# Optimization experiments

Measured on AMD Instinct MI355X. Metric: run time of the kernel, lower is better.

Reference implementation:

```python
import math
import jax, jax.numpy as jnp
from jax import lax
import numpy as np

D_MODEL = 1024
BATCH = 4
SEQ = 8192
DEPTH = 1
DEC_BATCH = 32
DEC_SEQ = 16
PAST_LEN = 1024

CHUNK = 64
N_BAND_CHUNKS = 8
HEAD_DIM = 64
A_HEADS = 4
A_WIDTH = A_HEADS * HEAD_DIM
REL_CLIP = 128
B_HEADS = 4
B_VDIM = 2 * HEAD_DIM
B_QK_WIDTH = B_HEADS * 2 * HEAD_DIM
B_WIDTH = B_HEADS * B_VDIM
M_HEADS = 4
M_WIDTH = M_HEADS * HEAD_DIM
N_MEM = 256
MIX_WIDTH = A_WIDTH + B_WIDTH + M_WIDTH
PROJ_WIDTHS = (A_WIDTH, A_WIDTH, A_WIDTH, B_QK_WIDTH, B_QK_WIDTH, B_WIDTH, M_WIDTH, MIX_WIDTH)
PROJ_TOTAL = sum(PROJ_WIDTHS)
PROJ_SPLITS = tuple(int(s) for s in np.cumsum(PROJ_WIDTHS)[:-1])
ROPE_THETA = 10000.0
Q_BLOCK = 128
DEEPNORM_ALPHA = (2.0 * DEPTH) ** 0.25
DEEPNORM_BETA = (8.0 * DEPTH) ** -0.25
LN_EPS = 1e-5
RMS_EPS = 1e-5
NEG_INF = -1e30


def layer_norm(x, g, b):
    xf = x.astype(jnp.float32)
    mu = jnp.mean(xf, -1, keepdims=True)
    var = jnp.mean(jnp.square(xf - mu), -1, keepdims=True)
    return ((xf - mu) * lax.rsqrt(var + LN_EPS) * g.astype(jnp.float32) + b.astype(jnp.float32)).astype(x.dtype)


def rope(x, pos):
    half = x.shape[-1] // 2
    inv = ROPE_THETA ** (-jnp.arange(half, dtype=jnp.float32) / half)
    ang = pos.astype(jnp.float32)[:, None] * inv[None, :]
    shape = (pos.shape[0],) + (1,) * (x.ndim - 3) + (half,)
    cos = jnp.cos(ang).reshape(shape)
    sin = jnp.sin(ang).reshape(shape)
    x1 = x[..., :half].astype(jnp.float32)
    x2 = x[..., half:].astype(jnp.float32)
    return jnp.concatenate([x1 * cos - x2 * sin, x2 * cos + x1 * sin], -1).astype(x.dtype)


def split_projection(x, w_in, pos):
    Bt, S, _ = x.shape
    h = jnp.einsum('bsd,de->bse', x, w_in)
    a_q, a_k, a_v, b_q, b_k, b_v, m_q, gate = jnp.split(h, PROJ_SPLITS, axis=-1)
    a_q = a_q.reshape(Bt, S, A_HEADS, HEAD_DIM)
    a_k = a_k.reshape(Bt, S, A_HEADS, HEAD_DIM)
    a_v = a_v.reshape(Bt, S, A_HEADS, HEAD_DIM)
    b_q = rope(b_q.reshape(Bt, S, B_HEADS, 2, HEAD_DIM), pos)
    b_k = rope(b_k.reshape(Bt, S, B_HEADS, 2, HEAD_DIM), pos)
    b_v = b_v.reshape(Bt, S, B_HEADS, B_VDIM)
    m_q = m_q.reshape(Bt, S, M_HEADS, HEAD_DIM)
    return a_q, a_k, a_v, b_q, b_k, b_v, m_q, gate


def rel_position_bias(table, dist):
    return table[:, jnp.clip(dist, -REL_CLIP, REL_CLIP) + REL_CLIP].astype(jnp.float32)


def band_attention_prompt(q, k, v, rel_bias):
    Bt, S, H, d = q.shape
    nc = S // CHUNK
    nb = N_BAND_CHUNKS + 1
    pad = ((0, 0), (N_BAND_CHUNKS, 0), (0, 0), (0, 0), (0, 0))
    kc = jnp.pad(k.reshape(Bt, nc, CHUNK, H, d), pad)
    vc = jnp.pad(v.reshape(Bt, nc, CHUNK, H, d), pad)
    k_band = jnp.concatenate([kc[:, j:j + nc] for j in range(nb)], axis=2)
    v_band = jnp.concatenate([vc[:, j:j + nc] for j in range(nb)], axis=2)
    qc = q.reshape(Bt, nc, CHUNK, H, d)
    s = jnp.einsum('bcqhd,bckhd->bchqk', qc, k_band).astype(jnp.float32) * (d ** -0.5)
    qi = jnp.arange(CHUNK)
    ki = jnp.arange(nb * CHUNK)
    dist = qi[:, None] + N_BAND_CHUNKS * CHUNK - ki[None, :]
    s = s + rel_position_bias(rel_bias, dist)[None, None]
    valid = (jnp.arange(nc)[:, None] + ki[None, :] // CHUNK) >= N_BAND_CHUNKS
    s = jnp.where(valid[None, :, None, None, :], s, NEG_INF)
    p = jax.nn.softmax(s, axis=-1)
    o = jnp.einsum('bchqk,bckhd->bcqhd', p.astype(v.dtype), v_band)
    return o.reshape(Bt, S, H, d)


def band_attention_sample(q, k_new, v_new, k_cache, v_cache, rel_bias):
    T = q.shape[1]
    R = k_cache.shape[1]
    k = jnp.concatenate([k_cache, k_new], axis=1)
    v = jnp.concatenate([v_cache, v_new], axis=1)
    s = jnp.einsum('bqhd,bkhd->bhqk', q, k).astype(jnp.float32) * (q.shape[-1] ** -0.5)
    dist = jnp.arange(T)[:, None] + R - jnp.arange(R + T)[None, :]
    s = s + rel_position_bias(rel_bias, dist)[None]
    p = jax.nn.softmax(s, axis=-1)
    return jnp.einsum('bhqk,bkhd->bqhd', p.astype(v.dtype), v)


def diff_lambda_value(lp, lambda_init):
    lpf = lp.astype(jnp.float32)
    return jnp.exp(jnp.sum(lpf[0] * lpf[1])) - jnp.exp(jnp.sum(lpf[2] * lpf[3])) + lambda_init


def diff_core(q, k, v, lam, mask):
    s = jnp.einsum('bqhmd,bkhmd->bhmqk', q, k).astype(jnp.float32) * (q.shape[-1] ** -0.5)
    if mask is not None:
        s = jnp.where(mask, s, NEG_INF)
    p = jax.nn.softmax(s, axis=-1)
    w = p[:, :, 0] - lam * p[:, :, 1]
    return jnp.einsum('bhqk,bkhe->bqhe', w.astype(v.dtype), v)


def diff_attention_prompt(q, k, v, lam):
    Bt, S, H, _, d = q.shape
    nblk = S // Q_BLOCK
    qb = jnp.moveaxis(q.reshape(Bt, nblk, Q_BLOCK, H, 2, d), 1, 0)
    k_chunk = jnp.arange(S) // CHUNK

    def block(args):
        qi, i = args
        q_chunk = (i * Q_BLOCK + jnp.arange(Q_BLOCK)) // CHUNK
        mask = k_chunk[None, :] <= q_chunk[:, None]
        return diff_core(qi, k, v, lam, mask)

    out = lax.map(block, (qb, jnp.arange(nblk)))
    return jnp.moveaxis(out, 0, 1).reshape(Bt, S, H, v.shape[-1])


def diff_post(o, g, lambda_init):
    of = o.astype(jnp.float32)
    of = of * lax.rsqrt(jnp.mean(of * of, -1, keepdims=True) + RMS_EPS) * g.astype(jnp.float32) * (1.0 - lambda_init)
    return of.astype(o.dtype)


def memory_kv(mem, w_mem_kv):
    Bt, N, _ = mem.shape
    kv = jnp.einsum('bnd,de->bne', mem, w_mem_kv)
    mk, mv = jnp.split(kv, 2, axis=-1)
    return mk.reshape(Bt, N, M_HEADS, HEAD_DIM), mv.reshape(Bt, N, M_HEADS, HEAD_DIM)


def memory_attention(q, mk, mv):
    s = jnp.einsum('bqhd,bkhd->bhqk', q, mk).astype(jnp.float32) * (q.shape[-1] ** -0.5)
    p = jax.nn.softmax(s, axis=-1)
    return jnp.einsum('bhqk,bkhd->bqhd', p.astype(mv.dtype), mv)


def merge_output(x, o_a, o_b, o_m, gate, w_out, g, b):
    Bt, S, _ = x.shape
    mixed = jnp.concatenate([o_a.reshape(Bt, S, A_WIDTH), o_b.reshape(Bt, S, B_WIDTH), o_m.reshape(Bt, S, M_WIDTH)], -1)
    y = jnp.einsum('bse,ed->bsd', mixed * jax.nn.silu(gate), w_out)
    return layer_norm(DEEPNORM_ALPHA * x + y, g, b)


def setup_inputs(seed: int = 0) -> dict:
    key = jax.random.key(seed)
    ks = jax.random.split(key, 18)
    a_rows = min(N_BAND_CHUNKS * CHUNK, PAST_LEN)
    nrm = jax.random.normal
    return {
        'x_prompt': nrm(ks[0], (BATCH, SEQ, D_MODEL), jnp.float32),
        'x_sample': nrm(ks[1], (DEC_BATCH, DEC_SEQ, D_MODEL), jnp.float32),
        'cache_a_k': nrm(ks[2], (DEPTH, DEC_BATCH, a_rows, A_HEADS, HEAD_DIM), jnp.float32),
        'cache_a_v': nrm(ks[3], (DEPTH, DEC_BATCH, a_rows, A_HEADS, HEAD_DIM), jnp.float32),
        'cache_b_k': nrm(ks[4], (DEPTH, DEC_BATCH, PAST_LEN, B_HEADS, 2, HEAD_DIM), jnp.float32),
        'cache_b_v': nrm(ks[5], (DEPTH, DEC_BATCH, PAST_LEN, B_HEADS, B_VDIM), jnp.float32),
        'cache_mem_k': nrm(ks[6], (DEPTH, DEC_BATCH, N_MEM, M_HEADS, HEAD_DIM), jnp.float32),
        'cache_mem_v': nrm(ks[7], (DEPTH, DEC_BATCH, N_MEM, M_HEADS, HEAD_DIM), jnp.float32),
        'mem_prompt': nrm(ks[8], (BATCH, N_MEM, D_MODEL), jnp.float32),
        'w_in': nrm(ks[9], (DEPTH, D_MODEL, PROJ_TOTAL), jnp.float32) * D_MODEL ** -0.5,
        'w_mem_kv': nrm(ks[10], (DEPTH, D_MODEL, 2 * M_WIDTH), jnp.float32) * D_MODEL ** -0.5,
        'a_rel_bias': nrm(ks[11], (DEPTH, A_HEADS, 2 * REL_CLIP + 1), jnp.float32) * 0.5,
        'diff_lambda': nrm(ks[12], (DEPTH, 4, HEAD_DIM), jnp.float32) * 0.1,
        'diff_subln_g': 1.0 + 0.05 * nrm(ks[13], (DEPTH, B_VDIM), jnp.float32),
        'w_out': nrm(ks[14], (DEPTH, MIX_WIDTH, D_MODEL), jnp.float32) * (MIX_WIDTH ** -0.5) * DEEPNORM_BETA,
        'ln_g': 1.0 + 0.05 * nrm(ks[15], (DEPTH, D_MODEL), jnp.float32),
        'ln_b': 0.05 * nrm(ks[16], (DEPTH, D_MODEL), jnp.float32),
    }


def reference(x_prompt, x_sample, cache_a_k, cache_a_v, cache_b_k, cache_b_v, cache_mem_k, cache_mem_v, mem_prompt,
              w_in, w_mem_kv, a_rel_bias, diff_lambda, diff_subln_g, w_out, ln_g, ln_b):
    S = x_prompt.shape[1]
    T = x_sample.shape[1]
    past = cache_b_k.shape[2]
    pos_p = jnp.arange(S)
    pos_s = past + jnp.arange(T)
    a_rows_p = min(N_BAND_CHUNKS * CHUNK, S)
    xp, xs = x_prompt, x_sample
    ak_p, av_p, bk_p, bv_p, mk_p, mv_p = [], [], [], [], [], []
    ak_s, av_s, bk_s, bv_s = [], [], [], []
    for layer in range(DEPTH):
        lambda_init = 0.8 - 0.6 * math.exp(-0.3 * layer)
        lam = diff_lambda_value(diff_lambda[layer], lambda_init)
        aq, ak, av, bq, bk, bv, mq, gate = split_projection(xp, w_in[layer], pos_p)
        mk, mv = memory_kv(mem_prompt, w_mem_kv[layer])
        o_a = band_attention_prompt(aq, ak, av, a_rel_bias[layer])
        o_b = diff_post(diff_attention_prompt(bq, bk, bv, lam), diff_subln_g[layer], lambda_init)
        o_m = memory_attention(mq, mk, mv)
        xp_next = merge_output(xp, o_a, o_b, o_m, gate, w_out[layer], ln_g[layer], ln_b[layer])
        ak_p.append(ak[:, S - a_rows_p:])
        av_p.append(av[:, S - a_rows_p:])
        bk_p.append(bk)
        bv_p.append(bv)
        mk_p.append(mk)
        mv_p.append(mv)
        sq, sk, sv, tq, tk, tv, nq, sgate = split_projection(xs, w_in[layer], pos_s)
        s_a = band_attention_sample(sq, sk, sv, cache_a_k[layer], cache_a_v[layer], a_rel_bias[layer])
        tk_all = jnp.concatenate([cache_b_k[layer], tk], axis=1)
        tv_all = jnp.concatenate([cache_b_v[layer], tv], axis=1)
        s_b = diff_post(diff_core(tq, tk_all, tv_all, lam, None), diff_subln_g[layer], lambda_init)
        s_m = memory_attention(nq, cache_mem_k[layer], cache_mem_v[layer])
        xs = merge_output(xs, s_a, s_b, s_m, sgate, w_out[layer], ln_g[layer], ln_b[layer])
        ak_s.append(sk)
        av_s.append(sv)
        bk_s.append(tk)
        bv_s.append(tv)
        xp = xp_next
    return (xp, xs,
            jnp.stack(ak_p), jnp.stack(av_p), jnp.stack(bk_p), jnp.stack(bv_p), jnp.stack(mk_p), jnp.stack(mv_p),
            jnp.stack(ak_s), jnp.stack(av_s), jnp.stack(bk_s), jnp.stack(bv_s))
```

## Files before the change

### kernel.hip

```cpp
#include <hip/hip_runtime.h>
#include <hip/hip_cooperative_groups.h>
#include <cstdio>
#include <cstdint>
namespace cg = cooperative_groups;

typedef unsigned short bf16_t;
typedef short bf16x8 __attribute__((ext_vector_type(8)));
typedef short s16x4 __attribute__((ext_vector_type(4)));
typedef float f32x16 __attribute__((ext_vector_type(16)));
typedef float f32x2_t __attribute__((ext_vector_type(2)));
typedef __bf16 bf16x2_t __attribute__((ext_vector_type(2)));
typedef unsigned u32x2 __attribute__((ext_vector_type(2)));
typedef unsigned u32x4 __attribute__((ext_vector_type(4)));
#define DI __device__ __forceinline__
#define MFMA32(a, b, c) __builtin_amdgcn_mfma_f32_32x32x16_bf16((a), (b), (c), 0, 0, 0)
#define LDS3 __attribute__((address_space(3)))

constexpr int D_MODEL = 1024, SEQ = 8192, NB = 4, NTOKP = NB * SEQ, SB = 32, ST = 16, NTOKS = SB * ST, NTOK = NTOKP + NTOKS;
constexpr int PAST = 1024, RA = 512, NMEM = 256, PROJ = 3584;
constexpr int SAK_ROWS = 576, SBK_ROWS = 1088;
constexpr int NTOKPAD = NTOK + 64;
constexpr float QSCALE = 0.125f * 1.4426950408889634f;
constexpr float LOG2E = 1.4426950408889634f;
constexpr float ALPHA = 1.189207115002721f;
// ... 252 lines not shown
        kw[col0] = f2bf(v0); kw[col1] = f2bf(v1);
        o[col0] = v0; o[col1] = v1;
      } else if (seg == 6) {
        bf16_t* q = (bf16_t*)(ob + OB_MQ) + (long)tok * 256;
        q[col0] = f2bf(v0 * QSCALE); q[col1] = f2bf(v1 * QSCALE);
      } else {
        bf16_t* g = (bf16_t*)(ws + WS_G) + (long)tok * 1024;
        const float s0 = v0 / (1.f + __expf(-v0)), s1 = v1 / (1.f + __expf(-v1));
        g[col0] = f2bf(s0); g[col1] = f2bf(s1);
      }
    }
  }
}

DI void mem_epilogue(const Params& p, int mt, int nt, f32x16 (&acc)[2][2]) {
  const int tid = threadIdx.x, lane = tid & 63, w = tid >> 6, wm = w >> 2, wn = w & 3, c = lane & 31, h = lane >> 5;
  const int n0 = nt * 256 + wn * 64;
  const bool isv = n0 >= 256;
  const int cb = isv ? n0 - 256 : n0;
  bf16_t* kw = (bf16_t*)(p.ws + (isv ? WS_MV : WS_MK));
  float* o = p.out + (isv ? O_MVP : O_MKP);
#pragma unroll
  for (int mi = 0; mi < 2; ++mi)
#pragma unroll
    for (int i = 0; i < 16; ++i) {
      const long row = mt * 128 + wm * 64 + mi * 32 + (i & 3) + 8 * (i >> 2) + 4 * h;
      const float v0 = acc[mi][0][i], v1 = acc[mi][1][i];
      kw[row * 256 + cb + c] = f2bf(v0); kw[row * 256 + cb + c + 32] = f2bf(v1);
      o[row * 256 + cb + c] = v0; o[row * 256 + cb + c + 32] = v1;
    }
}

DI void phase1(const Params& p) {
  constexpr int MT = NTOK / 128, NT = PROJ / 256, T1 = MT * NT, T2 = 8 * 2;
  const int G = gridDim.x;
  const int vid = (blockIdx.x & 7) * (G >> 3) + (blockIdx.x >> 3);
  const bf16_t* winT = (const bf16_t*)(p.ws + WS_WINT); const bf16_t* wmemT = (const bf16_t*)(p.ws + WS_WMEMT);
  const bf16_t* XB = (const bf16_t*)(p.ws + WS_XB); const bf16_t* MB = (const bf16_t*)(p.ws + WS_MB);
  f32x16 acc[2][2];
  for (int t = vid; t < T1 + T2; t += G) {
    if (t < T1) {
      const int mt = t / NT, nt = t - mt * NT;
      gemm_core(XB + (long)mt * 128 * 1024, 1024, winT + (long)nt * 256 * 1024, 1024, 1024, acc);
      proj_epilogue(p, mt, nt, acc);
    } else {
      const int u = t - T1, mt = u >> 1, nt = u & 1;
      gemm_core(MB + (long)mt * 128 * 1024, 1024, wmemT + (long)nt * 256 * 1024, 1024, 1024, acc);
      mem_epilogue(p, mt, nt, acc);
    }
  }
}

struct AttnItem {
  const bf16_t* q; const bf16_t* k; const bf16_t* v; bf16_t* g;
  int qs, ks, nkeys, rows, qpos0, kpos0, head0; bool bias;
};
constexpr int AK_RS = 272, AK_BYTES = 64 * AK_RS, AV_BYTES = 16384, A_BUF = AK_BYTES + AV_BYTES;
constexpr int A_BIAS_OFF = 2 * A_BUF;
constexpr int A_ITEM_OFF = 73728;

template <bool DIFF>
DI void attn_item(const AttnItem& it, float lam, const float* __restrict__ subg) {
  const int tid = threadIdx.x & 255, lane = tid & 63, w = tid >> 6, qh = w & 1, m = w >> 1, r = lane & 31, h = lane >> 5;
  constexpr int NDT = DIFF ? 4 : 2;
  const int ntiles = (it.nkeys + 63) >> 6;
  bf16x8 qf[4];
  {
    const bf16_t* qp = it.q + (long)(qh * 32 + r) * it.qs + m * 64 + 8 * h;
#pragma unroll
    for (int s = 0; s < 4; ++s) qf[s] = *(const bf16x8*)(qp + 16 * s);
  }
  f32x16 oacc[NDT];
#pragma unroll
  for (int d = 0; d < NDT; ++d)
#pragma unroll
    for (int i = 0; i < 16; ++i) oacc[d][i] = 0.f;
  float m_run = -1e30f, l_run = 0.f;
  u32x4 rk[4], rv[4];
  const int kch = tid & 15, krow = tid >> 4, vsub = tid & 3, vkey = tid >> 2;
  const bf16_t* kg = it.k + (long)krow * it.ks + kch * 8;
  const bf16_t* vg = it.v + (long)vkey * it.ks + vsub * 8;
#define A_LOAD(t)                                                                                                \
  {                                                                                                              \
    _Pragma("unroll") for (int i = 0; i < 4; ++i) rk[i] = *(const u32x4*)(kg + (long)((t) * 64 + 16 * i) * it.ks); \
    _Pragma("unroll") for (int i = 0; i < 4; ++i) rv[i] = *(const u32x4*)(vg + (long)((t) * 64) * it.ks + 32 * i); \
  }
#define A_WRITE(buf)                                                                                             \
  {                                                                                                              \
    char* Kb_ = g_lds + (buf) * A_BUF; char* Vb_ = Kb_ + AK_BYTES;                                               \
    _Pragma("unroll") for (int i = 0; i < 4; ++i) *(u32x4*)(Kb_ + (krow + 16 * i) * AK_RS + kch * 16) = rk[i];   \
    _Pragma("unroll") for (int i = 0; i < 4; ++i) *(u32x4*)(Vb_ + i * 4096 + vkey * 64 + vsub * 16) = rv[i];     \
  }
  A_LOAD(0);
  A_WRITE(0);
  __syncthreads();
  const int vlane = ((lane >> 4) & 1) * 32 + (lane & 3) * 8 + (4 * h + ((lane & 15) >> 2)) * 64;
  const float* biasT = (const float*)(g_lds + A_BIAS_OFF) + (it.head0 + m) * 257;
  const int qpos = it.qpos0 + qh * 32 + r;
  for (int t = 0; t < ntiles; ++t) {
    if (t + 1 < ntiles) A_LOAD(t + 1);
    const char* Kb = g_lds + (t & 1) * A_BUF; const char* Vb = Kb + AK_BYTES;
    f32x16 s0, s1;
#pragma unroll
    for (int i = 0; i < 16; ++i) { s0[i] = 0.f; s1[i] = 0.f; }
#pragma unroll
    for (int s = 0; s < 4; ++s) {
      const int co = (m * 64 + 16 * s + 8 * h) * 2;
      const bf16x8 k0 = *(const bf16x8*)(Kb + r * AK_RS + co);
      const bf16x8 k1 = *(const bf16x8*)(Kb + (32 + r) * AK_RS + co);
      s0 = MFMA32(k0, qf[s], s0);
      s1 = MFMA32(k1, qf[s], s1);
    }
    if (it.bias) {
      const int kb = it.kpos0 + t * 64 + 4 * h;
#pragma unroll
      for (int i = 0; i < 16; ++i) {
        const int kk = kb + (i & 3) + 8 * (i >> 2);
        int d0 = qpos - kk, d1 = d0 - 32;
        d0 = min(max(d0, -128), 128) + 128; d1 = min(max(d1, -128), 128) + 128;
        s0[i] += biasT[d0]; s1[i] += biasT[d1];
      }
    }
    if ((t + 1) * 64 > it.nkeys) {
      const int kb = t * 64 + 4 * h;
#pragma unroll
      for (int i = 0; i < 16; ++i) {
        const int kk = kb + (i & 3) + 8 * (i >> 2);
        if (kk >= it.nkeys) s0[i] = -1e30f;
        if (kk + 32 >= it.nkeys) s1[i] = -1e30f;
      }
    }
    float mx = fmaxf(s0[0], s1[0]);
#pragma unroll
    for (int i = 1; i < 16; ++i) mx = fmaxf(mx, fmaxf(s0[i], s1[i]));
    mx = fmaxf(mx, xor32f(mx));
    const float m_new = fmaxf(m_run, mx);
    const float alpha = fexp2(m_run - m_new);
    if (__builtin_amdgcn_ballot_w64(m_new > m_run) != 0ull) {
#pragma unroll
      for (int d = 0; d < NDT; ++d)
#pragma unroll
        for (int i = 0; i < 16; ++i) oacc[d][i] *= alpha;
    }
    l_run *= alpha;
    m_run = m_new;
    float ls = 0.f;
#pragma unroll
    for (int i = 0; i < 16; ++i) { s0[i] = fexp2(s0[i] - m_new); s1[i] = fexp2(s1[i] - m_new); ls += s0[i] + s1[i]; }
    l_run += ls;
    bf16x8 pf[4];
#pragma unroll
    for (int s2 = 0; s2 < 2; ++s2) {
      u32x4 a, b;
      a.x = cvtpk(s0[8 * s2 + 0], s0[8 * s2 + 1]); a.y = cvtpk(s0[8 * s2 + 2], s0[8 * s2 + 3]);
      a.z = cvtpk(s0[8 * s2 + 4], s0[8 * s2 + 5]); a.w = cvtpk(s0[8 * s2 + 6], s0[8 * s2 + 7]);
      b.x = cvtpk(s1[8 * s2 + 0], s1[8 * s2 + 1]); b.y = cvtpk(s1[8 * s2 + 2], s1[8 * s2 + 3]);
      b.z = cvtpk(s1[8 * s2 + 4], s1[8 * s2 + 5]); b.w = cvtpk(s1[8 * s2 + 6], s1[8 * s2 + 7]);
      pf[s2] = __builtin_bit_cast(bf16x8, a); pf[2 + s2] = __builtin_bit_cast(bf16x8, b);
    }
    const LDS3 char* vb3 = (const LDS3 char*)(Vb) + vlane + (DIFF ? 0 : m * 2 * 4096);
#pragma unroll
    for (int d = 0; d < NDT; ++d) {
#pragma unroll
      for (int ks = 0; ks < 4; ++ks) {
        const s16x4 lo = __builtin_bit_cast(s16x4, __builtin_amdgcn_ds_read_tr16_b64_v4i16((LDS3 s16x4*)(vb3 + d * 4096 + ks * 1024)));
        const s16x4 hi = __builtin_bit_cast(s16x4, __builtin_amdgcn_ds_read_tr16_b64_v4i16((LDS3 s16x4*)(vb3 + d * 4096 + ks * 1024 + 512)));
        const bf16x8 vf = __builtin_shufflevector(lo, hi, 0, 1, 2, 3, 4, 5, 6, 7);
        oacc[d] = MFMA32(vf, pf[ks], oacc[d]);
      }
    }
    if (t + 1 < ntiles) A_WRITE((t + 1) & 1);
    __syncthreads();
  }
#undef A_LOAD
#undef A_WRITE
  const float l_tot = l_run + xor32f(l_run);
  const float inv = 1.f / l_tot;
  const int q = qh * 32 + r;
  if (!DIFF) {
    if (q < it.rows) {
      bf16_t* gp = it.g + (long)q * 1024 + m * 64 + 4 * h;
      u32x2 gvv[NDT][4];
#pragma unroll
      for (int d = 0; d < NDT; ++d)
#pragma unroll
        for (int g4 = 0; g4 < 4; ++g4) gvv[d][g4] = *(const u32x2*)(gp + d * 32 + 8 * g4);
#pragma unroll
      for (int d = 0; d < NDT; ++d)
#pragma unroll
        for (int g4 = 0; g4 < 4; ++g4) {
          u32x2* ptr = (u32x2*)(gp + d * 32 + 8 * g4);
          const u32x2 gv = gvv[d][g4];
          u32x2 o;
          o.x = cvtpk(oacc[d][4 * g4 + 0] * inv * bflo(gv.x), oacc[d][4 * g4 + 1] * inv * bfhi(gv.x));
          o.y = cvtpk(oacc[d][4 * g4 + 2] * inv * bflo(gv.y), oacc[d][4 * g4 + 3] * inv * bfhi(gv.y));
          *ptr = o;
        }
    }
  } else {
    float* xb = (float*)g_lds + qh * 4096 + lane;
    if (m == 1) {
      const float sc = lam * inv;
#pragma unroll
      for (int d = 0; d < NDT; ++d)
#pragma unroll
        for (int i = 0; i < 16; ++i) xb[(d * 16 + i) * 64] = oacc[d][i] * sc;
    }
    __syncthreads();
    if (m == 0) {
      float ss = 0.f;
#pragma unroll
      for (int d = 0; d < NDT; ++d)
#pragma unroll
        for (int i = 0; i < 16; ++i) { const float o = oacc[d][i] * inv - xb[(d * 16 + i) * 64]; oacc[d][i] = o; ss += o * o; }
      ss += xor32f(ss);
      const float rn = rsqrtf(ss * (1.f / 128.f) + 1e-5f) * 0.8f;
      if (q < it.rows) {
        bf16_t* gp = it.g + (long)q * 1024 + 4 * h;
        u32x2 gvv[NDT][4];
#pragma unroll
        for (int d = 0; d < NDT; ++d)
#pragma unroll
          for (int g4 = 0; g4 < 4; ++g4) gvv[d][g4] = *(const u32x2*)(gp + d * 32 + 8 * g4);
#pragma unroll
        for (int d = 0; d < NDT; ++d)
#pragma unroll
          for (int g4 = 0; g4 < 4; ++g4) {
            const float4 sg = *(const float4*)(subg + d * 32 + 8 * g4 + 4 * h);
            u32x2* ptr = (u32x2*)(gp + d * 32 + 8 * g4);
            const u32x2 gv = gvv[d][g4];
            u32x2 o;
            o.x = cvtpk(oacc[d][4 * g4 + 0] * rn * sg.x * bflo(gv.x), oacc[d][4 * g4 + 1] * rn * sg.y * bfhi(gv.x));
            o.y = cvtpk(oacc[d][4 * g4 + 2] * rn * sg.z * bflo(gv.y), oacc[d][4 * g4 + 3] * rn * sg.w * bfhi(gv.y));
            *ptr = o;
          }
      }
    }
    __syncthreads();
  }
}

DI void phase2(const Params& p) {
  char* ws = p.ws;
  const int tid = threadIdx.x & 255;
  float* biasT = (float*)(g_lds + A_BIAS_OFF);
  for (int i = tid; i < 4 * 257; i += 256) biasT[i] = p.relb[i] * LOG2E;
  float s1 = 0.f, s2 = 0.f;
  for (int i = 0; i < 64; ++i) { s1 += p.dlam[i] * p.dlam[64 + i]; s2 += p.dlam[128 + i] * p.dlam[192 + i]; }
  const float lam = expf(s1) - expf(s2) + 0.2f;
  __syncthreads();
  int* ctr = (int*)(ws + WS_CTR);
  int* s_item = (int*)(g_lds + A_ITEM_OFF);
  const char* ob = (const char*)p.out;
  const bf16_t* AQ = (const bf16_t*)(ob + OB_AQ); const bf16_t* AK = (const bf16_t*)(ob + OB_AK); const bf16_t* AV = (const bf16_t*)(ob + OB_AV);
  const bf16_t* BQ = (const bf16_t*)(ob + OB_BQ); const bf16_t* BK = (const bf16_t*)(ob + OB_BK); const bf16_t* BV = (const bf16_t*)(ws + WS_BV);
  const bf16_t* MQ = (const bf16_t*)(ob + OB_MQ); const bf16_t* MK = (const bf16_t*)(ws + WS_MK); const bf16_t* MV = (const bf16_t*)(ws + WS_MV);
  const bf16_t* SAK = (const bf16_t*)(ws + WS_SAK); const bf16_t* SAV = (const bf16_t*)(ws + WS_SAV);
  const bf16_t* SBK = (const bf16_t*)(ws + WS_SBK); const bf16_t* SBV = (const bf16_t*)(ws + WS_SBV);
  const bf16_t* SMK = (const bf16_t*)(ws + WS_SMK); const bf16_t* SMV = (const bf16_t*)(ws + WS_SMV);
  bf16_t* G = (bf16_t*)(ws + WS_G);
  constexpr int N_BP = 2048, N_BS = 128, N_AP = 1024, N_AS = 64, N_MP = 1024, N_MS = 64;
  constexpr int N_ALL = N_BP + N_BS + N_AP + N_AS + N_MP + N_MS;
  int* s_pair = (int*)(g_lds_all + 2 * TEAM_LDS);
  (void)s_item;
  for (;;) {
    if (threadIdx.x == 0) *s_pair = atomicAdd(ctr, 1);
    __syncthreads();
    const int pair = *s_pair;
    __syncthreads();
    if (pair >= N_ALL / 2) break;
    int item = 2 * pair + TEAM;
    AttnItem it;
    it.bias = false; it.qpos0 = 0; it.kpos0 = 0; it.head0 = 0; it.rows = 64;
    if (item < N_BP) {
      const int c = 127 - (item >> 4), bh = item & 15, b = bh >> 2, hh = bh & 3;
      const long tok0 = (long)b * SEQ + c * 64;
      it.q = BQ + tok0 * 512 + hh * 128; it.k = BK + (long)b * SEQ * 512 + hh * 128; it.v = BV + (long)b * SEQ * 512 + hh * 128;
      it.qs = 512; it.ks = 512; it.nkeys = (c + 1) * 64; it.g = G + tok0 * 1024 + 256 + hh * 128;
      attn_item<true>(it, lam, p.subg);
      continue;
    }
    item -= N_BP;
    if (item < N_BS) {
      const int b = item >> 2, hh = item & 3;
      const long tok0 = NTOKP + b * ST;
      it.q = BQ + tok0 * 512 + hh * 128; it.k = SBK + (long)b * SBK_ROWS * 512 + hh * 128; it.v = SBV + (long)b * SBK_ROWS * 512 + hh * 128;
      it.qs = 512; it.ks = 512; it.nkeys = PAST + ST; it.rows = ST; it.g = G + tok0 * 1024 + 256 + hh * 128;
      attn_item<true>(it, lam, p.subg);
      continue;
    }
    item -= N_BS;
    if (item < N_AP) {
      const int c = 127 - (item >> 3), bh = item & 7, b = bh >> 1, hp = bh & 1;
      const int cs = c > 8 ? c - 8 : 0;
      const long tok0 = (long)b * SEQ + c * 64, k0 = (long)b * SEQ + cs * 64;
      it.q = AQ + tok0 * 256 + hp * 128; it.k = AK + k0 * 256 + hp * 128; it.v = AV + k0 * 256 + hp * 128;
      it.qs = 256; it.ks = 256; it.nkeys = (c - cs + 1) * 64; it.g = G + tok0 * 1024 + hp * 128;
      it.bias = true; it.qpos0 = c * 64; it.kpos0 = cs * 64; it.head0 = hp * 2;
    } else if ((item -= N_AP) < N_AS) {
      const int b = item >> 1, hp = item & 1;
      const long tok0 = NTOKP + b * ST;
      it.q = AQ + tok0 * 256 + hp * 128; it.k = SAK + (long)b * SAK_ROWS * 256 + hp * 128; it.v = SAV + (long)b * SAK_ROWS * 256 + hp * 128;
      it.qs = 256; it.ks = 256; it.nkeys = RA + ST; it.rows = ST; it.g = G + tok0 * 1024 + hp * 128;
      it.bias = true; it.qpos0 = RA; it.kpos0 = 0; it.head0 = hp * 2;
    } else if ((item -= N_AS) < N_MP) {
      const int c = item >> 3, bh = item & 7, b = bh >> 1, hp = bh & 1;
      const long tok0 = (long)b * SEQ + c * 64;
      it.q = MQ + tok0 * 256 + hp * 128; it.k = MK + (long)b * NMEM * 256 + hp * 128; it.v = MV + (long)b * NMEM * 256 + hp * 128;
      it.qs = 256; it.ks = 256; it.nkeys = NMEM; it.g = G + tok0 * 1024 + 768 + hp * 128;
    } else {
      item -= N_MP;
      const int b = item >> 1, hp = item & 1;
      const long tok0 = NTOKP + b * ST;
      it.q = MQ + tok0 * 256 + hp * 128; it.k = SMK + (long)b * NMEM * 256 + hp * 128; it.v = SMV + (long)b * NMEM * 256 + hp * 128;
      it.qs = 256; it.ks = 256; it.nkeys = NMEM; it.rows = ST; it.g = G + tok0 * 1024 + 768 + hp * 128;
    }
    attn_item<false>(it, lam, p.subg);
  }
}

DI void phase3(const Params& p) {
  constexpr int MT = NTOK / 128, NT = 4, T3 = MT * NT;
  const int G = gridDim.x;
  const int vid = (blockIdx.x & 7) * (G >> 3) + (blockIdx.x >> 3);
  const bf16_t* Gm = (const bf16_t*)(p.ws + WS_G); const bf16_t* woutT = (const bf16_t*)(p.ws + WS_WOUTT);
  const int tid = threadIdx.x, lane = tid & 63, w = tid >> 6, wm = w >> 2, wn = w & 3, c = lane & 31, h = lane >> 5;
  f32x16 acc[2][2];
  for (int t = vid; t < T3; t += G) {
    const int mt = t >> 2, nt = t & 3;
    gemm_core(Gm + (long)mt * 128 * 1024, 1024, woutT + (long)nt * 256 * 1024, 1024, 1024, acc);
    const float* xrow = (mt < NTOKP / 128) ? p.xp + (long)mt * 128 * 1024 : p.xs + (long)(mt - NTOKP / 128) * 128 * 1024;
    float* orow = p.out + O_Y + (long)mt * 128 * 1024;
    const int col = nt * 256 + wn * 64 + c;
#pragma unroll
    for (int mi = 0; mi < 2; ++mi) {
      float x0[16], x1[16];
#pragma unroll
      for (int i = 0; i < 16; ++i) {
        const long row = wm * 64 + mi * 32 + (i & 3) + 8 * (i >> 2) + 4 * h;
        x0[i] = xrow[row * 1024 + col]; x1[i] = xrow[row * 1024 + col + 32];
      }
#pragma unroll
      for (int i = 0; i < 16; ++i) {
        const long row = wm * 64 + mi * 32 + (i & 3) + 8 * (i >> 2) + 4 * h;
        orow[row * 1024 + col] = acc[mi][0][i] + ALPHA * x0[i];
        orow[row * 1024 + col + 32] = acc[mi][1][i] + ALPHA * x1[i];
      }
    }
  }
}

DI void phase4(const Params& p) {
  const int lane = threadIdx.x & 63, w = threadIdx.x >> 6;
  for (int row = blockIdx.x * 8 + w; row < NTOK; row += gridDim.x * 8) {
    float* y = p.out + O_Y + (long)row * 1024;
    float4 v[4];
#pragma unroll
    for (int j = 0; j < 4; ++j) v[j] = *(const float4*)(y + j * 256 + lane * 4);
    float s = 0.f;
#pragma unroll
    for (int j = 0; j < 4; ++j) s += v[j].x + v[j].y + v[j].z + v[j].w;
#pragma unroll
    for (int o = 1; o < 64; o <<= 1) s += __shfl_xor(s, o);
    const float mu = s * (1.f / 1024.f);
    float q = 0.f;
#pragma unroll
    for (int j = 0; j < 4; ++j) { const float a = v[j].x - mu, b = v[j].y - mu, c = v[j].z - mu, d = v[j].w - mu; q += a * a + b * b + c * c + d * d; }
#pragma unroll
    for (int o = 1; o < 64; o <<= 1) q += __shfl_xor(q, o);
    const float rs = rsqrtf(q * (1.f / 1024.f) + 1e-5f);
#pragma unroll
    for (int j = 0; j < 4; ++j) {
      const float4 g = *(const float4*)(p.ln_g + j * 256 + lane * 4), b = *(const float4*)(p.ln_b + j * 256 + lane * 4);
      float4 o;
      o.x = (v[j].x - mu) * rs * g.x + b.x; o.y = (v[j].y - mu) * rs * g.y + b.y; o.z = (v[j].z - mu) * rs * g.z + b.z; o.w = (v[j].w - mu) * rs * g.w + b.w;
      *(float4*)(y + j * 256 + lane * 4) = o;
    }
  }
}

DI void grid_barrier(unsigned* bar, unsigned target) {
  asm volatile("s_waitcnt vmcnt(0) lgkmcnt(0)" ::: "memory");
  __builtin_amdgcn_fence(__ATOMIC_RELEASE, "agent");
  asm volatile("s_waitcnt vmcnt(0)" ::: "memory");
  __syncthreads();
  if (threadIdx.x == 0) {
    __hip_atomic_fetch_add(bar, 1u, __ATOMIC_RELAXED, __HIP_MEMORY_SCOPE_AGENT);
    while (__hip_atomic_load(bar, __ATOMIC_RELAXED, __HIP_MEMORY_SCOPE_AGENT) < target) __builtin_amdgcn_s_sleep(4);
  }
  __syncthreads();
  __builtin_amdgcn_fence(__ATOMIC_ACQUIRE, "agent");
  asm volatile("s_waitcnt vmcnt(0)" ::: "memory");
}
__global__ void __launch_bounds__(512) fwd_megakernel(Params p) {
  cg::grid_group grid = cg::this_grid();
  unsigned* bar = (unsigned*)(p.ws + WS_CTR + 64);
  const unsigned nb = gridDim.x;
  phase0(p);
  grid.sync();
// ... 36 lines not shown
```

Baseline: 1.877 ms.

## Process two query chunks per 512-thread attention item sharing K/V tiles

Attention work items now cover two adjacent 64-row query chunks, and all 8 waves of the 512-thread block share one K/V tile stream instead of two independent 256-thread teams. Each half computes only over its valid tile range (tlo/thi), so the band and causal masks still hold. Q fragments move to LDS to relieve register pressure, and the prefetch becomes a two-stage register-to-LDS pipeline. A BIAS template parameter removes the runtime bias branch, and the phase3 residual epilogue is split with sched barriers to limit live registers. The main gain comes from halving K/V loads for overlapping chunks. In exchange, some tiles are idle for one half of the block, and item granularity is coarser.

New measurement: 1.669 ms. 11.1% less time.

```diff
diff --git a/kernel.hip b/kernel.hip
--- a/kernel.hip
+++ b/kernel.hip
@@ -328,23 +328,33 @@
 }
 
 struct AttnItem {
-  const bf16_t* q; const bf16_t* k; const bf16_t* v; bf16_t* g;
-  int qs, ks, nkeys, rows, qpos0, kpos0, head0; bool bias;
+  const bf16_t* q0; const bf16_t* q1;
+  const bf16_t* k; const bf16_t* v;
+  bf16_t* g0; bf16_t* g1;
+  int qs, ks, ntiles, nkeys;
+  int tlo0, thi0, tlo1, thi1;
+  int rows0, rows1;
+  int qpos0, qpos1, kpos0, head0; bool bias;
 };
 constexpr int AK_RS = 272, AK_BYTES = 64 * AK_RS, AV_BYTES = 16384, A_BUF = AK_BYTES + AV_BYTES;
 constexpr int A_BIAS_OFF = 2 * A_BUF;
-constexpr int A_ITEM_OFF = 73728;
-
-template <bool DIFF>
+constexpr int A_ITEM_OFF = 2 * TEAM_LDS;
+constexpr int A_Q_OFF = 73728;
+
+template <bool DIFF, bool BIAS>
 DI void attn_item(const AttnItem& it, float lam, const float* __restrict__ subg) {
-  const int tid = threadIdx.x & 255, lane = tid & 63, w = tid >> 6, qh = w & 1, m = w >> 1, r = lane & 31, h = lane >> 5;
+  const int tid = threadIdx.x, lane = tid & 63, w = tid >> 6, r = lane & 31, h = lane >> 5;
+  const int half = __builtin_amdgcn_readfirstlane(w >> 2), qh = w & 1, m = (w >> 1) & 1;
   constexpr int NDT = DIFF ? 4 : 2;
-  const int ntiles = (it.nkeys + 63) >> 6;
-  bf16x8 qf[4];
+  const int ntiles = it.ntiles;
+  const int tlo = half ? it.tlo1 : it.tlo0, thi = half ? it.thi1 : it.thi0, rows = half ? it.rows1 : it.rows0;
+  const bf16_t* qbase = half ? it.q1 : it.q0;
+  bf16_t* gbase = half ? it.g1 : it.g0;
+  char* qlds = g_lds_all + A_Q_OFF + w * 4096 + lane * 16;
   {
-    const bf16_t* qp = it.q + (long)(qh * 32 + r) * it.qs + m * 64 + 8 * h;
-#pragma unroll
-    for (int s = 0; s < 4; ++s) qf[s] = *(const bf16x8*)(qp + 16 * s);
+    const bf16_t* qp = qbase + (long)(qh * 32 + r) * it.qs + m * 64 + 8 * h;
+#pragma unroll
+    for (int s = 0; s < 4; ++s) *(bf16x8*)(qlds + s * 1024) = *(const bf16x8*)(qp + 16 * s);
   }
   f32x16 oacc[NDT];
 #pragma unroll
@@ -352,110 +362,109 @@
 #pragma unroll
     for (int i = 0; i < 16; ++i) oacc[d][i] = 0.f;
   float m_run = -1e30f, l_run = 0.f;
-  u32x4 rk[4], rv[4];
-  const int kch = tid & 15, krow = tid >> 4, vsub = tid & 3, vkey = tid >> 2;
+  u32x4 rk0[2], rv0[2];
+  const int kch = tid & 15, krow = tid >> 4, vsub = tid & 3, vkey = (tid >> 2) & 63, vd = tid >> 8;
   const bf16_t* kg = it.k + (long)krow * it.ks + kch * 8;
-  const bf16_t* vg = it.v + (long)vkey * it.ks + vsub * 8;
-#define A_LOAD(t)                                                                                                \
+  const bf16_t* vg = it.v + (long)vkey * it.ks + vd * 32 + vsub * 8;
+#define A_LOAD(RK, RV, t)                                                                                        \
   {                                                                                                              \
-    _Pragma("unroll") for (int i = 0; i < 4; ++i) rk[i] = *(const u32x4*)(kg + (long)((t) * 64 + 16 * i) * it.ks); \
-    _Pragma("unroll") for (int i = 0; i < 4; ++i) rv[i] = *(const u32x4*)(vg + (long)((t) * 64) * it.ks + 32 * i); \
-  }
-#define A_WRITE(buf)                                                                                             \
+    _Pragma("unroll") for (int i = 0; i < 2; ++i) RK[i] = *(const u32x4*)(kg + (long)((t) * 64 + 32 * i) * it.ks); \
+    _Pragma("unroll") for (int i = 0; i < 2; ++i) RV[i] = *(const u32x4*)(vg + (long)((t) * 64) * it.ks + 64 * i); \
+  }
+#define A_WRITE(RK, RV, stage)                                                                                   \
   {                                                                                                              \
-    char* Kb_ = g_lds + (buf) * A_BUF; char* Vb_ = Kb_ + AK_BYTES;                                               \
-    _Pragma("unroll") for (int i = 0; i < 4; ++i) *(u32x4*)(Kb_ + (krow + 16 * i) * AK_RS + kch * 16) = rk[i];   \
-    _Pragma("unroll") for (int i = 0; i < 4; ++i) *(u32x4*)(Vb_ + i * 4096 + vkey * 64 + vsub * 16) = rv[i];     \
-  }
-  A_LOAD(0);
-  A_WRITE(0);
+    char* Kb_ = g_lds_all + (stage) * A_BUF; char* Vb_ = Kb_ + AK_BYTES;                                         \
+    _Pragma("unroll") for (int i = 0; i < 2; ++i) *(u32x4*)(Kb_ + (krow + 32 * i) * AK_RS + kch * 16) = RK[i];   \
+    _Pragma("unroll") for (int i = 0; i < 2; ++i) *(u32x4*)(Vb_ + (vd + 2 * i) * 4096 + vkey * 64 + vsub * 16) = RV[i]; \
+  }
+  const int vlane = ((lane >> 4) & 1) * 32 + (lane & 3) * 8 + (4 * h + ((lane & 15) >> 2)) * 64;
+  const float* biasT = (const float*)(g_lds_all + A_BIAS_OFF) + (it.head0 + m) * 257;
+  const int qpos = (half ? it.qpos1 : it.qpos0) + qh * 32 + r;
+#define A_COMPUTE(t, stage)                                                                                      \
+  if ((t) >= tlo && (t) < thi) {                                                                                 \
+    const char* Kb = g_lds_all + (stage) * A_BUF; const char* Vb = Kb + AK_BYTES;                                \
+    f32x16 s0, s1;                                                                                               \
+    _Pragma("unroll") for (int i = 0; i < 16; ++i) { s0[i] = 0.f; s1[i] = 0.f; }                                 \
+    _Pragma("unroll") for (int s = 0; s < 4; ++s) {                                                              \
+      const int co = (m * 64 + 16 * s + 8 * h) * 2;                                                              \
+      const bf16x8 k0 = *(const bf16x8*)(Kb + r * AK_RS + co);                                                   \
+      const bf16x8 k1 = *(const bf16x8*)(Kb + (32 + r) * AK_RS + co);                                            \
+      const bf16x8 qfs = *(const bf16x8*)(qlds + s * 1024);                                                      \
+      s0 = MFMA32(k0, qfs, s0);                                                                                  \
+      s1 = MFMA32(k1, qfs, s1);                                                                                  \
+    }                                                                                                            \
+    if (BIAS) {                                                                                                  \
+      const int kb = it.kpos0 + (t) * 64 + 4 * h;                                                                \
+      _Pragma("unroll") for (int i = 0; i < 16; ++i) {                                                           \
+        const int kk = kb + (i & 3) + 8 * (i >> 2);                                                              \
+        int d0 = qpos - kk, d1 = d0 - 32;                                                                        \
+        d0 = min(max(d0, -128), 128) + 128; d1 = min(max(d1, -128), 128) + 128;                                  \
+        s0[i] += biasT[d0]; s1[i] += biasT[d1];                                                                  \
+      }                                                                                                          \
+    }                                                                                                            \
+    if (((t) + 1) * 64 > it.nkeys) {                                                                             \
+      const int kb = (t) * 64 + 4 * h;                                                                           \
+      _Pragma("unroll") for (int i = 0; i < 16; ++i) {                                                           \
+        const int kk = kb + (i & 3) + 8 * (i >> 2);                                                              \
+        if (kk >= it.nkeys) s0[i] = -1e30f;                                                                      \
+        if (kk + 32 >= it.nkeys) s1[i] = -1e30f;                                                                 \
+      }                                                                                                          \
+    }                                                                                                            \
+    float mx = fmaxf(s0[0], s1[0]);                                                                              \
+    _Pragma("unroll") for (int i = 1; i < 16; ++i) mx = fmaxf(mx, fmaxf(s0[i], s1[i]));                          \
+    mx = fmaxf(mx, xor32f(mx));                                                                                  \
+    const float m_new = fmaxf(m_run, mx);                                                                        \
+    const float alpha = fexp2(m_run - m_new);                                                                    \
+    if (__builtin_amdgcn_ballot_w64(m_new > m_run) != 0ull) {                                                    \
+      _Pragma("unroll") for (int d = 0; d < NDT; ++d)                                                            \
+        _Pragma("unroll") for (int i = 0; i < 16; ++i) oacc[d][i] *= alpha;                                      \
+    }                                                                                                            \
+    l_run *= alpha;                                                                                              \
+    m_run = m_new;                                                                                               \
+    float ls = 0.f;                                                                                              \
+    _Pragma("unroll") for (int i = 0; i < 16; ++i) { s0[i] = fexp2(s0[i] - m_new); s1[i] = fexp2(s1[i] - m_new); ls += s0[i] + s1[i]; } \
+    l_run += ls;                                                                                                 \
+    bf16x8 pf[4];                                                                                                \
+    _Pragma("unroll") for (int s2 = 0; s2 < 2; ++s2) {                                                           \
+      u32x4 a, b;                                                                                                \
+      a.x = cvtpk(s0[8 * s2 + 0], s0[8 * s2 + 1]); a.y = cvtpk(s0[8 * s2 + 2], s0[8 * s2 + 3]);                  \
+      a.z = cvtpk(s0[8 * s2 + 4], s0[8 * s2 + 5]); a.w = cvtpk(s0[8 * s2 + 6], s0[8 * s2 + 7]);                  \
+      b.x = cvtpk(s1[8 * s2 + 0], s1[8 * s2 + 1]); b.y = cvtpk(s1[8 * s2 + 2], s1[8 * s2 + 3]);                  \
+      b.z = cvtpk(s1[8 * s2 + 4], s1[8 * s2 + 5]); b.w = cvtpk(s1[8 * s2 + 6], s1[8 * s2 + 7]);                  \
+      pf[s2] = __builtin_bit_cast(bf16x8, a); pf[2 + s2] = __builtin_bit_cast(bf16x8, b);                        \
+    }                                                                                                            \
+    const LDS3 char* vb3 = (const LDS3 char*)(Vb) + vlane + (DIFF ? 0 : m * 2 * 4096);                           \
+    _Pragma("unroll") for (int ks = 0; ks < 4; ++ks) {                                                           \
+      _Pragma("unroll") for (int d = 0; d < NDT; ++d) {                                                          \
+        const s16x4 lo = __builtin_bit_cast(s16x4, __builtin_amdgcn_ds_read_tr16_b64_v4i16((LDS3 s16x4*)(vb3 + d * 4096 + ks * 1024))); \
+        const s16x4 hi = __builtin_bit_cast(s16x4, __builtin_amdgcn_ds_read_tr16_b64_v4i16((LDS3 s16x4*)(vb3 + d * 4096 + ks * 1024 + 512))); \
+        const bf16x8 vf = __builtin_shufflevector(lo, hi, 0, 1, 2, 3, 4, 5, 6, 7);                               \
+        oacc[d] = MFMA32(vf, pf[ks], oacc[d]);                                                                   \
+      }                                                                                                          \
+      __builtin_amdgcn_sched_barrier(0);                                                                         \
+    }                                                                                                            \
+  }
+  A_LOAD(rk0, rv0, 0);
+  A_WRITE(rk0, rv0, 0);
+  if (ntiles > 1) A_LOAD(rk0, rv0, 1);
   __syncthreads();
-  const int vlane = ((lane >> 4) & 1) * 32 + (lane & 3) * 8 + (4 * h + ((lane & 15) >> 2)) * 64;
-  const float* biasT = (const float*)(g_lds + A_BIAS_OFF) + (it.head0 + m) * 257;
-  const int qpos = it.qpos0 + qh * 32 + r;
+#pragma unroll 1
   for (int t = 0; t < ntiles; ++t) {
-    if (t + 1 < ntiles) A_LOAD(t + 1);
-    const char* Kb = g_lds + (t & 1) * A_BUF; const char* Vb = Kb + AK_BYTES;
-    f32x16 s0, s1;
-#pragma unroll
-    for (int i = 0; i < 16; ++i) { s0[i] = 0.f; s1[i] = 0.f; }
-#pragma unroll
-    for (int s = 0; s < 4; ++s) {
-      const int co = (m * 64 + 16 * s + 8 * h) * 2;
-      const bf16x8 k0 = *(const bf16x8*)(Kb + r * AK_RS + co);
-      const bf16x8 k1 = *(const bf16x8*)(Kb + (32 + r) * AK_RS + co);
-      s0 = MFMA32(k0, qf[s], s0);
-      s1 = MFMA32(k1, qf[s], s1);
-    }
-    if (it.bias) {
-      const int kb = it.kpos0 + t * 64 + 4 * h;
-#pragma unroll
-      for (int i = 0; i < 16; ++i) {
-        const int kk = kb + (i & 3) + 8 * (i >> 2);
-        int d0 = qpos - kk, d1 = d0 - 32;
-        d0 = min(max(d0, -128), 128) + 128; d1 = min(max(d1, -128), 128) + 128;
-        s0[i] += biasT[d0]; s1[i] += biasT[d1];
-      }
-    }
-    if ((t + 1) * 64 > it.nkeys) {
-      const int kb = t * 64 + 4 * h;
-#pragma unroll
-      for (int i = 0; i < 16; ++i) {
-        const int kk = kb + (i & 3) + 8 * (i >> 2);
-        if (kk >= it.nkeys) s0[i] = -1e30f;
-        if (kk + 32 >= it.nkeys) s1[i] = -1e30f;
-      }
-    }
-    float mx = fmaxf(s0[0], s1[0]);
-#pragma unroll
-    for (int i = 1; i < 16; ++i) mx = fmaxf(mx, fmaxf(s0[i], s1[i]));
-    mx = fmaxf(mx, xor32f(mx));
-    const float m_new = fmaxf(m_run, mx);
-    const float alpha = fexp2(m_run - m_new);
-    if (__builtin_amdgcn_ballot_w64(m_new > m_run) != 0ull) {
-#pragma unroll
-      for (int d = 0; d < NDT; ++d)
-#pragma unroll
-        for (int i = 0; i < 16; ++i) oacc[d][i] *= alpha;
-    }
-    l_run *= alpha;
-    m_run = m_new;
-    float ls = 0.f;
-#pragma unroll
-    for (int i = 0; i < 16; ++i) { s0[i] = fexp2(s0[i] - m_new); s1[i] = fexp2(s1[i] - m_new); ls += s0[i] + s1[i]; }
-    l_run += ls;
-    bf16x8 pf[4];
-#pragma unroll
-    for (int s2 = 0; s2 < 2; ++s2) {
-      u32x4 a, b;
-      a.x = cvtpk(s0[8 * s2 + 0], s0[8 * s2 + 1]); a.y = cvtpk(s0[8 * s2 + 2], s0[8 * s2 + 3]);
-      a.z = cvtpk(s0[8 * s2 + 4], s0[8 * s2 + 5]); a.w = cvtpk(s0[8 * s2 + 6], s0[8 * s2 + 7]);
-      b.x = cvtpk(s1[8 * s2 + 0], s1[8 * s2 + 1]); b.y = cvtpk(s1[8 * s2 + 2], s1[8 * s2 + 3]);
-      b.z = cvtpk(s1[8 * s2 + 4], s1[8 * s2 + 5]); b.w = cvtpk(s1[8 * s2 + 6], s1[8 * s2 + 7]);
-      pf[s2] = __builtin_bit_cast(bf16x8, a); pf[2 + s2] = __builtin_bit_cast(bf16x8, b);
-    }
-    const LDS3 char* vb3 = (const LDS3 char*)(Vb) + vlane + (DIFF ? 0 : m * 2 * 4096);
-#pragma unroll
-    for (int d = 0; d < NDT; ++d) {
-#pragma unroll
-      for (int ks = 0; ks < 4; ++ks) {
-        const s16x4 lo = __builtin_bit_cast(s16x4, __builtin_amdgcn_ds_read_tr16_b64_v4i16((LDS3 s16x4*)(vb3 + d * 4096 + ks * 1024)));
-        const s16x4 hi = __builtin_bit_cast(s16x4, __builtin_amdgcn_ds_read_tr16_b64_v4i16((LDS3 s16x4*)(vb3 + d * 4096 + ks * 1024 + 512)));
-        const bf16x8 vf = __builtin_shufflevector(lo, hi, 0, 1, 2, 3, 4, 5, 6, 7);
-        oacc[d] = MFMA32(vf, pf[ks], oacc[d]);
-      }
-    }
-    if (t + 1 < ntiles) A_WRITE((t + 1) & 1);
+    const int par = t & 1;
+    if (t + 1 < ntiles) A_WRITE(rk0, rv0, par ^ 1);
+    if (t + 2 < ntiles) A_LOAD(rk0, rv0, t + 2);
+    A_COMPUTE(t, par);
     __syncthreads();
   }
 #undef A_LOAD
 #undef A_WRITE
+#undef A_COMPUTE
   const float l_tot = l_run + xor32f(l_run);
   const float inv = 1.f / l_tot;
   const int q = qh * 32 + r;
   if (!DIFF) {
-    if (q < it.rows) {
-      bf16_t* gp = it.g + (long)q * 1024 + m * 64 + 4 * h;
+    if (q < rows) {
+      bf16_t* gp = gbase + (long)q * 1024 + m * 64 + 4 * h;
       u32x2 gvv[NDT][4];
 #pragma unroll
       for (int d = 0; d < NDT; ++d)
@@ -474,7 +483,7 @@
         }
     }
   } else {
-    float* xb = (float*)g_lds + qh * 4096 + lane;
+    float* xb = (float*)g_lds_all + half * 8192 + qh * 4096 + lane;
     if (m == 1) {
       const float sc = lam * inv;
 #pragma unroll
@@ -491,8 +500,8 @@
         for (int i = 0; i < 16; ++i) { const float o = oacc[d][i] * inv - xb[(d * 16 + i) * 64]; oacc[d][i] = o; ss += o * o; }
       ss += xor32f(ss);
       const float rn = rsqrtf(ss * (1.f / 128.f) + 1e-5f) * 0.8f;
-      if (q < it.rows) {
-        bf16_t* gp = it.g + (long)q * 1024 + 4 * h;
+      if (q < rows) {
+        bf16_t* gp = gbase + (long)q * 1024 + 4 * h;
         u32x2 gvv[NDT][4];
 #pragma unroll
         for (int d = 0; d < NDT; ++d)
@@ -518,15 +527,14 @@
 
 DI void phase2(const Params& p) {
   char* ws = p.ws;
-  const int tid = threadIdx.x & 255;
-  float* biasT = (float*)(g_lds + A_BIAS_OFF);
-  for (int i = tid; i < 4 * 257; i += 256) biasT[i] = p.relb[i] * LOG2E;
+  float* biasT = (float*)(g_lds_all + A_BIAS_OFF);
+  for (int i = threadIdx.x; i < 4 * 257; i += 512) biasT[i] = p.relb[i] * LOG2E;
   float s1 = 0.f, s2 = 0.f;
   for (int i = 0; i < 64; ++i) { s1 += p.dlam[i] * p.dlam[64 + i]; s2 += p.dlam[128 + i] * p.dlam[192 + i]; }
   const float lam = expf(s1) - expf(s2) + 0.2f;
   __syncthreads();
   int* ctr = (int*)(ws + WS_CTR);
-  int* s_item = (int*)(g_lds + A_ITEM_OFF);
+  int* s_item = (int*)(g_lds_all + A_ITEM_OFF);
   const char* ob = (const char*)p.out;
   const bf16_t* AQ = (const bf16_t*)(ob + OB_AQ); const bf16_t* AK = (const bf16_t*)(ob + OB_AK); const bf16_t* AV = (const bf16_t*)(ob + OB_AV);
   const bf16_t* BQ = (const bf16_t*)(ob + OB_BQ); const bf16_t* BK = (const bf16_t*)(ob + OB_BK); const bf16_t* BV = (const bf16_t*)(ws + WS_BV);
@@ -535,63 +543,78 @@
   const bf16_t* SBK = (const bf16_t*)(ws + WS_SBK); const bf16_t* SBV = (const bf16_t*)(ws + WS_SBV);
   const bf16_t* SMK = (const bf16_t*)(ws + WS_SMK); const bf16_t* SMV = (const bf16_t*)(ws + WS_SMV);
   bf16_t* G = (bf16_t*)(ws + WS_G);
-  constexpr int N_BP = 2048, N_BS = 128, N_AP = 1024, N_AS = 64, N_MP = 1024, N_MS = 64;
+  constexpr int N_BP = 1024, N_BS = 128, N_AP = 512, N_AS = 64, N_MP = 512, N_MS = 64;
   constexpr int N_ALL = N_BP + N_BS + N_AP + N_AS + N_MP + N_MS;
-  int* s_pair = (int*)(g_lds_all + 2 * TEAM_LDS);
-  (void)s_item;
   for (;;) {
-    if (threadIdx.x == 0) *s_pair = atomicAdd(ctr, 1);
+    if (threadIdx.x == 0) *s_item = atomicAdd(ctr, 1);
     __syncthreads();
-    const int pair = *s_pair;
+    int item = *s_item;
     __syncthreads();
-    if (pair >= N_ALL / 2) break;
-    int item = 2 * pair + TEAM;
+    if (item >= N_ALL) break;
     AttnItem it;
-    it.bias = false; it.qpos0 = 0; it.kpos0 = 0; it.head0 = 0; it.rows = 64;
+    it.bias = false; it.qpos0 = 0; it.qpos1 = 0; it.kpos0 = 0; it.head0 = 0; it.rows0 = 64; it.rows1 = 64;
     if (item < N_BP) {
-      const int c = 127 - (item >> 4), bh = item & 15, b = bh >> 2, hh = bh & 3;
-      const long tok0 = (long)b * SEQ + c * 64;
-      it.q = BQ + tok0 * 512 + hh * 128; it.k = BK + (long)b * SEQ * 512 + hh * 128; it.v = BV + (long)b * SEQ * 512 + hh * 128;
-      it.qs = 512; it.ks = 512; it.nkeys = (c + 1) * 64; it.g = G + tok0 * 1024 + 256 + hh * 128;
-      attn_item<true>(it, lam, p.subg);
+      const int j = 63 - (item >> 4), bh = item & 15, b = bh >> 2, hh = bh & 3;
+      const long tok0 = (long)b * SEQ + j * 128;
+      it.q0 = BQ + tok0 * 512 + hh * 128; it.q1 = it.q0 + 64 * 512;
+      it.k = BK + (long)b * SEQ * 512 + hh * 128; it.v = BV + (long)b * SEQ * 512 + hh * 128;
+      it.qs = 512; it.ks = 512; it.ntiles = 2 * j + 2; it.nkeys = it.ntiles * 64;
+      it.tlo0 = 0; it.thi0 = 2 * j + 1; it.tlo1 = 0; it.thi1 = 2 * j + 2;
+      it.g0 = G + tok0 * 1024 + 256 + hh * 128; it.g1 = it.g0 + 64 * 1024;
+      attn_item<true, false>(it, lam, p.subg);
       continue;
     }
     item -= N_BP;
     if (item < N_BS) {
       const int b = item >> 2, hh = item & 3;
       const long tok0 = NTOKP + b * ST;
-      it.q = BQ + tok0 * 512 + hh * 128; it.k = SBK + (long)b * SBK_ROWS * 512 + hh * 128; it.v = SBV + (long)b * SBK_ROWS * 512 + hh * 128;
-      it.qs = 512; it.ks = 512; it.nkeys = PAST + ST; it.rows = ST; it.g = G + tok0 * 1024 + 256 + hh * 128;
-      attn_item<true>(it, lam, p.subg);
+      it.q0 = BQ + tok0 * 512 + hh * 128; it.q1 = it.q0;
+      it.k = SBK + (long)b * SBK_ROWS * 512 + hh * 128; it.v = SBV + (long)b * SBK_ROWS * 512 + hh * 128;
+      it.qs = 512; it.ks = 512; it.ntiles = 17; it.nkeys = PAST + ST;
+      it.tlo0 = 0; it.thi0 = 17; it.tlo1 = 0; it.thi1 = 0; it.rows0 = ST; it.rows1 = 0;
+      it.g0 = G + tok0 * 1024 + 256 + hh * 128; it.g1 = it.g0;
+      attn_item<true, false>(it, lam, p.subg);
       continue;
     }
     item -= N_BS;
     if (item < N_AP) {
-      const int c = 127 - (item >> 3), bh = item & 7, b = bh >> 1, hp = bh & 1;
-      const int cs = c > 8 ? c - 8 : 0;
-      const long tok0 = (long)b * SEQ + c * 64, k0 = (long)b * SEQ + cs * 64;
-      it.q = AQ + tok0 * 256 + hp * 128; it.k = AK + k0 * 256 + hp * 128; it.v = AV + k0 * 256 + hp * 128;
-      it.qs = 256; it.ks = 256; it.nkeys = (c - cs + 1) * 64; it.g = G + tok0 * 1024 + hp * 128;
-      it.bias = true; it.qpos0 = c * 64; it.kpos0 = cs * 64; it.head0 = hp * 2;
+      const int j = 63 - (item >> 3), bh = item & 7, b = bh >> 1, hp = bh & 1;
+      const int c0 = 2 * j, c1 = c0 + 1, cs0 = c0 > 8 ? c0 - 8 : 0, cs1 = c1 > 8 ? c1 - 8 : 0;
+      const long tok0 = (long)b * SEQ + c0 * 64, k0 = (long)b * SEQ + cs0 * 64;
+      it.q0 = AQ + tok0 * 256 + hp * 128; it.q1 = it.q0 + 64 * 256;
+      it.k = AK + k0 * 256 + hp * 128; it.v = AV + k0 * 256 + hp * 128;
+      it.qs = 256; it.ks = 256; it.ntiles = c1 - cs0 + 1; it.nkeys = it.ntiles * 64;
+      it.tlo0 = 0; it.thi0 = c0 - cs0 + 1; it.tlo1 = cs1 - cs0; it.thi1 = it.ntiles;
+      it.g0 = G + tok0 * 1024 + hp * 128; it.g1 = it.g0 + 64 * 1024;
+      it.bias = true; it.qpos0 = c0 * 64; it.qpos1 = c1 * 64; it.kpos0 = cs0 * 64; it.head0 = hp * 2;
     } else if ((item -= N_AP) < N_AS) {
       const int b = item >> 1, hp = item & 1;
       const long tok0 = NTOKP + b * ST;
-      it.q = AQ + tok0 * 256 + hp * 128; it.k = SAK + (long)b * SAK_ROWS * 256 + hp * 128; it.v = SAV + (long)b * SAK_ROWS * 256 + hp * 128;
-      it.qs = 256; it.ks = 256; it.nkeys = RA + ST; it.rows = ST; it.g = G + tok0 * 1024 + hp * 128;
-      it.bias = true; it.qpos0 = RA; it.kpos0 = 0; it.head0 = hp * 2;
+      it.q0 = AQ + tok0 * 256 + hp * 128; it.q1 = it.q0;
+      it.k = SAK + (long)b * SAK_ROWS * 256 + hp * 128; it.v = SAV + (long)b * SAK_ROWS * 256 + hp * 128;
+      it.qs = 256; it.ks = 256; it.ntiles = 9; it.nkeys = RA + ST;
+      it.tlo0 = 0; it.thi0 = 9; it.tlo1 = 0; it.thi1 = 0; it.rows0 = ST; it.rows1 = 0;
+      it.g0 = G + tok0 * 1024 + hp * 128; it.g1 = it.g0;
+      it.bias = true; it.qpos0 = RA; it.qpos1 = RA; it.kpos0 = 0; it.head0 = hp * 2;
     } else if ((item -= N_AS) < N_MP) {
-      const int c = item >> 3, bh = item & 7, b = bh >> 1, hp = bh & 1;
-      const long tok0 = (long)b * SEQ + c * 64;
-      it.q = MQ + tok0 * 256 + hp * 128; it.k = MK + (long)b * NMEM * 256 + hp * 128; it.v = MV + (long)b * NMEM * 256 + hp * 128;
-      it.qs = 256; it.ks = 256; it.nkeys = NMEM; it.g = G + tok0 * 1024 + 768 + hp * 128;
+      const int j = item >> 3, bh = item & 7, b = bh >> 1, hp = bh & 1;
+      const long tok0 = (long)b * SEQ + j * 128;
+      it.q0 = MQ + tok0 * 256 + hp * 128; it.q1 = it.q0 + 64 * 256;
+      it.k = MK + (long)b * NMEM * 256 + hp * 128; it.v = MV + (long)b * NMEM * 256 + hp * 128;
+      it.qs = 256; it.ks = 256; it.ntiles = 4; it.nkeys = NMEM;
+      it.tlo0 = 0; it.thi0 = 4; it.tlo1 = 0; it.thi1 = 4;
+      it.g0 = G + tok0 * 1024 + 768 + hp * 128; it.g1 = it.g0 + 64 * 1024;
     } else {
       item -= N_MP;
       const int b = item >> 1, hp = item & 1;
       const long tok0 = NTOKP + b * ST;
-      it.q = MQ + tok0 * 256 + hp * 128; it.k = SMK + (long)b * NMEM * 256 + hp * 128; it.v = SMV + (long)b * NMEM * 256 + hp * 128;
-      it.qs = 256; it.ks = 256; it.nkeys = NMEM; it.rows = ST; it.g = G + tok0 * 1024 + 768 + hp * 128;
-    }
-    attn_item<false>(it, lam, p.subg);
+      it.q0 = MQ + tok0 * 256 + hp * 128; it.q1 = it.q0;
+      it.k = SMK + (long)b * NMEM * 256 + hp * 128; it.v = SMV + (long)b * NMEM * 256 + hp * 128;
+      it.qs = 256; it.ks = 256; it.ntiles = 4; it.nkeys = NMEM;
+      it.tlo0 = 0; it.thi0 = 4; it.tlo1 = 0; it.thi1 = 0; it.rows0 = ST; it.rows1 = 0;
+      it.g0 = G + tok0 * 1024 + 768 + hp * 128; it.g1 = it.g0;
+    }
+    if (it.bias) attn_item<false, true>(it, lam, p.subg); else attn_item<false, false>(it, lam, p.subg);
   }
 }
 
@@ -610,17 +633,20 @@
     const int col = nt * 256 + wn * 64 + c;
 #pragma unroll
     for (int mi = 0; mi < 2; ++mi) {
-      float x0[16], x1[16];
-#pragma unroll
-      for (int i = 0; i < 16; ++i) {
-        const long row = wm * 64 + mi * 32 + (i & 3) + 8 * (i >> 2) + 4 * h;
-        x0[i] = xrow[row * 1024 + col]; x1[i] = xrow[row * 1024 + col + 32];
-      }
-#pragma unroll
-      for (int i = 0; i < 16; ++i) {
-        const long row = wm * 64 + mi * 32 + (i & 3) + 8 * (i >> 2) + 4 * h;
-        orow[row * 1024 + col] = acc[mi][0][i] + ALPHA * x0[i];
-        orow[row * 1024 + col + 32] = acc[mi][1][i] + ALPHA * x1[i];
+#pragma unroll
+      for (int nj = 0; nj < 2; ++nj) {
+        float x0[16];
+#pragma unroll
+        for (int i = 0; i < 16; ++i) {
+          const long row = wm * 64 + mi * 32 + (i & 3) + 8 * (i >> 2) + 4 * h;
+          x0[i] = xrow[row * 1024 + col + 32 * nj];
+        }
+#pragma unroll
+        for (int i = 0; i < 16; ++i) {
+          const long row = wm * 64 + mi * 32 + (i & 3) + 8 * (i >> 2) + 4 * h;
+          orow[row * 1024 + col + 32 * nj] = acc[mi][nj][i] + ALPHA * x0[i];
+        }
+        __builtin_amdgcn_sched_barrier(0);
       }
     }
   }
```
